# Kernel optimization log

Hardware: AMD Instinct MI355X
Metric: run time of the kernel (lower is better)

Reference implementation:

```python
"""Hybrid chunk-causal streaming-encoder trunk (2 layers) with parallel head groups.

Each layer:
  h = RMSNorm(x)
  z = h @ W_in  (one combined projection; columns partitioned into
      [FoX q | FoX k | FoX v | FoX forget logits | Diff q | Diff k | Diff v])
  group A: forgetting attention (FoX), 8 heads x 64, strictly causal per frame,
           logit[t,s] += sum_{s<j<=t} log sigmoid(w_f.x_j + b_f)
  group B: differential attention, 4 heads (two 64-dim softmax maps per head,
           128-dim values), block-causal chunk mask, T5 relative-position bias
           (shared table) on both maps, per-head RMSNorm * (1 - lambda_init)
  x = x + concat(A, B) @ W_out
  x = x + relu(RMSNorm(x) @ W1)^2 @ W2
Final RMSNorm.

Inputs: x (BATCH, SEQ, D_MODEL) float32 plus parameters. Output: (BATCH, SEQ, D_MODEL).
"""
import math
import jax, jax.numpy as jnp
from jax import lax
import numpy as np

D_MODEL = 1024
BATCH = 2
SEQ = 16384
DEPTH = 2

CHUNK = 64
QBLK = 128
FOX_HEADS = 8
FOX_HEAD_DIM = 64
FOX_WIDTH = FOX_HEADS * FOX_HEAD_DIM
DIFF_HEADS = 4
DIFF_HEAD_DIM = 64
DIFF_V_DIM = 2 * DIFF_HEAD_DIM
DIFF_WIDTH = DIFF_HEADS * DIFF_V_DIM
DIFF_QK_WIDTH = DIFF_HEADS * 2 * DIFF_HEAD_DIM
MIX_WIDTH = FOX_WIDTH + DIFF_WIDTH
IN_COLS = 3 * FOX_WIDTH + FOX_HEADS + 2 * DIFF_QK_WIDTH + DIFF_WIDTH
D_FF = 4 * D_MODEL
N_BUCKETS = 32
MAX_DISTANCE = 128
NORM_EPS = 1e-5
SUBLN_EPS = 1e-5
FORGET_BIAS_INIT = 4.0


def rmsnorm(x, g, eps=NORM_EPS):
    xf = x.astype(jnp.float32)
    y = xf * lax.rsqrt(jnp.mean(xf * xf, axis=-1, keepdims=True) + eps)
    return (y * g.astype(jnp.float32)).astype(x.dtype)


def t5_bucket(rel):
    """Bidirectional T5 bucketing of rel = key_pos - query_pos into N_BUCKETS."""
    half = N_BUCKETS // 2
    max_exact = half // 2
    ret = jnp.where(rel > 0, half, 0)
    n = jnp.abs(rel)
    nf = jnp.maximum(n, 1).astype(jnp.float32)
    large = max_exact + (jnp.log(nf / max_exact) / math.log(MAX_DISTANCE / max_exact)
                         * (half - max_exact)).astype(jnp.int32)
    large = jnp.minimum(large, half - 1)
    return ret + jnp.where(n < max_exact, n, large)


def to_blocks(t):
    b, h, s = t.shape[:3]
    t = t.reshape((b, h, s // QBLK, QBLK) + t.shape[3:])
    return jnp.moveaxis(t, 2, 0)


def from_blocks(t):
    nb, b, h, qb, d = t.shape
    return jnp.moveaxis(t, 0, 2).reshape(b, h, nb * qb, d)


def fox_attention(q, k, v, logf):
    """Forgetting attention. q,k,v: (B,H,S,dh); logf: (B,H,S) float32 log forget gates."""
    s_len = q.shape[2]
    scale = 1.0 / math.sqrt(q.shape[-1])
    c = jnp.cumsum(logf, axis=-1)
    kpos = jnp.arange(s_len)
    nb = s_len // QBLK

    def body(args):
        i, qb, cb = args
        qpos = i * QBLK + jnp.arange(QBLK)
        s = jnp.einsum('bhqd,bhkd->bhqk', qb, k).astype(jnp.float32) * scale
        s = s + cb[..., :, None] - c[..., None, :]
        mask = kpos[None, :] <= qpos[:, None]
        s = jnp.where(mask, s, -jnp.inf)
        p = jax.nn.softmax(s, axis=-1)
        return jnp.einsum('bhqk,bhkd->bhqd', p.astype(v.dtype), v)

    out = lax.map(body, (jnp.arange(nb), to_blocks(q), to_blocks(c)))
    return from_blocks(out)


def diff_attention(q1, q2, k1, k2, v, lam, table):
    """Differential attention with T5 bias and block-causal chunk mask.
    q*,k*: (B,H,S,d); v: (B,H,S,2d); lam: scalar float32; table: (N_BUCKETS,H)."""
    s_len = q1.shape[2]
    scale = 1.0 / math.sqrt(q1.shape[-1])
    kpos = jnp.arange(s_len)
    nb = s_len // QBLK
    tab = table.astype(jnp.float32)

    def body(args):
        i, q1b, q2b = args
        qpos = i * QBLK + jnp.arange(QBLK)
        rel = kpos[None, :] - qpos[:, None]
        bias = jnp.moveaxis(tab[t5_bucket(rel)], -1, 0)
        mask = (kpos // CHUNK)[None, :] <= (qpos // CHUNK)[:, None]

        def probs(qb, kk):
            s = jnp.einsum('bhqd,bhkd->bhqk', qb, kk).astype(jnp.float32) * scale + bias
            return jax.nn.softmax(jnp.where(mask, s, -jnp.inf), axis=-1)

        p = probs(q1b, k1) - lam * probs(q2b, k2)
        return jnp.einsum('bhqk,bhkd->bhqd', p.astype(v.dtype), v)

    out = lax.map(body, (jnp.arange(nb), to_blocks(q1), to_blocks(q2)))
    return from_blocks(out)


def setup_inputs(seed: int = 0) -> dict:
    key = jax.random.key(seed)
    ks = jax.random.split(key, 16)
    nrm = jax.random.normal
    f32 = jnp.float32
    return {
        "x": nrm(ks[0], (BATCH, SEQ, D_MODEL), f32),
        "w_in": nrm(ks[1], (DEPTH, D_MODEL, IN_COLS), f32) * D_MODEL ** -0.5,
        "b_f": FORGET_BIAS_INIT + 0.1 * nrm(ks[2], (DEPTH, FOX_HEADS), f32),
        "lambda_q1": 0.1 * nrm(ks[3], (DEPTH, DIFF_HEAD_DIM), f32),
        "lambda_k1": 0.1 * nrm(ks[4], (DEPTH, DIFF_HEAD_DIM), f32),
        "lambda_q2": 0.1 * nrm(ks[5], (DEPTH, DIFF_HEAD_DIM), f32),
        "lambda_k2": 0.1 * nrm(ks[6], (DEPTH, DIFF_HEAD_DIM), f32),
        "subln_g": 1.0 + 0.02 * nrm(ks[7], (DEPTH, DIFF_V_DIM), f32),
        "w_out": nrm(ks[8], (DEPTH, MIX_WIDTH, D_MODEL), f32) * MIX_WIDTH ** -0.5,
        "norm_attn_g": 1.0 + 0.02 * nrm(ks[9], (DEPTH, D_MODEL), f32),
        "norm_mlp_g": 1.0 + 0.02 * nrm(ks[10], (DEPTH, D_MODEL), f32),
        "w_mlp_in": nrm(ks[11], (DEPTH, D_MODEL, D_FF), f32) * D_MODEL ** -0.5,
        "w_mlp_out": nrm(ks[12], (DEPTH, D_FF, D_MODEL), f32) * D_FF ** -0.5,
        "rel_bias_table": 0.5 * nrm(ks[13], (N_BUCKETS, DIFF_HEADS), f32),
        "final_norm_g": 1.0 + 0.02 * nrm(ks[14], (D_MODEL,), f32),
    }


def reference(x, w_in, b_f, lambda_q1, lambda_k1, lambda_q2, lambda_k2, subln_g,
              w_out, norm_attn_g, norm_mlp_g, w_mlp_in, w_mlp_out,
              rel_bias_table, final_norm_g):
    B, S, _ = x.shape
    splits = np.cumsum([FOX_WIDTH, FOX_WIDTH, FOX_WIDTH, FOX_HEADS,
                        DIFF_QK_WIDTH, DIFF_QK_WIDTH])

    def heads(t, h):
        return t.reshape(B, S, h, -1).transpose(0, 2, 1, 3)

    for l in range(DEPTH):
        h = rmsnorm(x, norm_attn_g[l])
        z = h @ w_in[l]
        fq, fk, fv, ff, dq, dk, dv = jnp.split(z, splits, axis=-1)

        logf = jax.nn.log_sigmoid(ff.astype(jnp.float32) + b_f[l].astype(jnp.float32))
        logf = logf.transpose(0, 2, 1)
        fox_out = fox_attention(heads(fq, FOX_HEADS), heads(fk, FOX_HEADS),
                                heads(fv, FOX_HEADS), logf)
        fox_out = fox_out.transpose(0, 2, 1, 3).reshape(B, S, FOX_WIDTH)

        dq = dq.reshape(B, S, DIFF_HEADS, 2, DIFF_HEAD_DIM)
        dk = dk.reshape(B, S, DIFF_HEADS, 2, DIFF_HEAD_DIM)
        q1 = dq[..., 0, :].transpose(0, 2, 1, 3)
        q2 = dq[..., 1, :].transpose(0, 2, 1, 3)
        k1 = dk[..., 0, :].transpose(0, 2, 1, 3)
        k2 = dk[..., 1, :].transpose(0, 2, 1, 3)
        vv = heads(dv, DIFF_HEADS)
        lambda_init = 0.8 - 0.6 * math.exp(-0.3 * l)
        lam = (jnp.exp(jnp.sum(lambda_q1[l].astype(jnp.float32) * lambda_k1[l].astype(jnp.float32)))
               - jnp.exp(jnp.sum(lambda_q2[l].astype(jnp.float32) * lambda_k2[l].astype(jnp.float32)))
               + lambda_init)
        d_out = diff_attention(q1, q2, k1, k2, vv, lam, rel_bias_table)
        d_out = rmsnorm(d_out, subln_g[l], SUBLN_EPS) * (1.0 - lambda_init)
        d_out = d_out.transpose(0, 2, 1, 3).reshape(B, S, DIFF_WIDTH)

        mixed = jnp.concatenate([fox_out, d_out], axis=-1)
        x = x + mixed @ w_out[l]

        h = rmsnorm(x, norm_mlp_g[l])
        x = x + jnp.square(jax.nn.relu(h @ w_mlp_in[l])) @ w_mlp_out[l]

    return rmsnorm(x, final_norm_g)
```

## Files before the change

kernel.hip:

```cpp
#include <hip/hip_runtime.h>
#include <cstdio>
#include <cstdint>
__device__ __forceinline__ float shx(float v, int k, int lane) { return __builtin_bit_cast(float, __builtin_amdgcn_ds_bpermute((lane ^ k) << 2, __builtin_bit_cast(int, v))); }
__device__ __forceinline__ float shl_(float v, int src, int lane) { (void)lane; return __builtin_bit_cast(float, __builtin_amdgcn_ds_bpermute(src << 2, __builtin_bit_cast(int, v))); }
namespace pg8 {
#define PG8_LAS __attribute__((address_space(3)))
typedef unsigned short bf16_t;
typedef short bf16x8 __attribute__((ext_vector_type(8)));
typedef float f32x4 __attribute__((ext_vector_type(4)));
typedef unsigned u32x4 __attribute__((ext_vector_type(4)));
constexpr int BM = 256, BK = 64, HALF = 128, HTB = HALF * BK * 2  , STAGE_BYTES = 8 * HTB, NXCD = 8, WGM = 8;

__host__ __device__ __forceinline__ int lds_byte(int r, int c) { const int st = (r >> 4) * 2 + (c >> 5), rr = r & 15, cc = c & 31, ob = rr * 64 + cc * 2; return st * 1024 + (ob ^ (((ob >> 9) & 1) << 5)); }
__host__ __device__ __forceinline__ void stage_rc(int b, int& R, int& C) { const int st = b / 1024, sb = b % 1024, swz = sb ^ (((sb >> 9) & 1) << 5); R = (st >> 1) * 16 + swz / 64; C = (st & 1) * 32 + (swz % 64) / 2; }
__host__ __device__ __forceinline__ int perm32(int rho) { const int n = rho >> 4, i = rho & 15; return 8 * (i >> 2) + 4 * n + (i & 3); }

struct Unit { int pm, pn; };
struct Gemm { const bf16_t* A; const bf16_t* Bt; int M, N, K; };

struct StaticOrder {
    int nM, nN, nwg, G, c;
    __host__ __device__ void init(int M, int N, int G_, int c_) { nM = M / BM; nN = N / BM; nwg = nM * nN; G = G_; c = c_; }
    __host__ __device__ bool next(int i, Unit& u) const {
        const long L = (long)i * G + c; if (L >= nwg) return false;
// ... 17 lines not shown
    static constexpr bool PERM = true, AFTER_DRAIN = false;
    bf16_t* Z; const PG8_LAS float* rtab;     const float* ssq; const float* bf; float* logf2; unsigned* nrm;
    __device__ __forceinline__ void operator()(const f32x4 (&acc)[2][2][4][2], const Unit& u, int wr, int wc, int fr, int fq, int ui) const {
        const int row0 = u.pm * BM + wr * 64 + fr;
        float rs[2][4];
#pragma unroll
        for (int ai = 0; ai < 2; ++ai)
#pragma unroll
            for (int m = 0; m < 4; ++m) rs[ai][m] = rtab[ui * 256 + wr * 64 + fr + ai * HALF + m * 16];
        if (u.pn < 12) {
            const float sc = (u.pn < 2 || u.pn == 6 || u.pn == 7) ? QC2 : 1.f;
            const int col0 = u.pn * BM + wc * 32 + 8 * fq;
#pragma unroll
            for (int ai = 0; ai < 2; ++ai)
#pragma unroll
                for (int m = 0; m < 4; ++m) { bf16_t* rowp = Z + (size_t)(row0 + ai * HALF + m * 16) * ZPITCH + col0; const float s = rs[ai][m] * sc;
#pragma unroll
                    for (int bj = 0; bj < 2; ++bj) { const f32x4 v0 = acc[ai][bj][m][0] * s, v1 = acc[ai][bj][m][1] * s; u32x4 w;
                        w.x = cvt_pk_bf16(v0[0], v0[1]); w.y = cvt_pk_bf16(v0[2], v0[3]); w.z = cvt_pk_bf16(v1[0], v1[1]); w.w = cvt_pk_bf16(v1[2], v1[3]);
                        *(u32x4*)(rowp + bj * HALF) = w; } }
            if ((u.pn >= 2 && u.pn < 4) || (u.pn >= 6 && u.pn < 10)) {
                const int which = u.pn < 4 ? (u.pn >> 1) : 2 + ((u.pn - 6) >> 1);
                float mx[2] = {0.f, 0.f};
#pragma unroll
                for (int ai = 0; ai < 2; ++ai)
#pragma unroll
                    for (int m = 0; m < 4; ++m) { const float s = rs[ai][m] * sc;
#pragma unroll
                        for (int bj = 0; bj < 2; ++bj) { const f32x4 v0 = acc[ai][bj][m][0] * s, v1 = acc[ai][bj][m][1] * s;
                            float p = (v0[0] * v0[0] + v0[1] * v0[1]) + (v0[2] * v0[2] + v0[3] * v0[3]) + (v1[0] * v1[0] + v1[1] * v1[1]) + (v1[2] * v1[2] + v1[3] * v1[3]);
                            p += shx(p, 16, fr + 16 * fq); p += shx(p, 32, fr + 16 * fq); mx[bj] = fmaxf(mx[bj], p); } }
#pragma unroll
                for (int bj = 0; bj < 2; ++bj) { float m = mx[bj]; { const int ln = fr + 16 * fq; m = fmaxf(m, shx(m, 1, ln)); m = fmaxf(m, shx(m, 2, ln)); m = fmaxf(m, shx(m, 4, ln)); m = fmaxf(m, shx(m, 8, ln)); }
                    if (fr == 0 && fq == 0) atomicMax(nrm + (((which * 2 + (u.pm >> 6)) * 8 + (u.pn & 1) * 4 + bj * 2 + (wc >> 1)) * 2 + (wc & 1)), __float_as_uint(m)); }
            }
        } else if (wc == 0 && fq == 0) {
#pragma unroll
            for (int ai = 0; ai < 2; ++ai)
#pragma unroll
                for (int m = 0; m < 4; ++m) { const int row = row0 + ai * HALF + m * 16, b = row / SEQ_, s = row % SEQ_; const float r = rs[ai][m];
#pragma unroll
                    for (int j = 0; j < 8; ++j) { const float a = (j < 4) ? acc[ai][0][m][0][j & 3] : acc[ai][0][m][1][j & 3]; const float z = a * r + bf[j];
                        const float ls = fminf(z, 0.f) - log1pf(expf(-fabsf(z)));
                        logf2[(size_t)(b * 8 + j) * SEQ_ + s] = ls * 1.4426950408889634f; } }
        }
    }
};
struct EpiRelu2 {
    static constexpr bool PERM = true, AFTER_DRAIN = false;
    bf16_t* H; const PG8_LAS float* rtab;
    __device__ __forceinline__ void operator()(const f32x4 (&acc)[2][2][4][2], const Unit& u, int wr, int wc, int fr, int fq, int ui) const {
        const int row0 = u.pm * BM + wr * 64 + fr, col0 = u.pn * BM + wc * 32 + 8 * fq;
#pragma unroll
        for (int ai = 0; ai < 2; ++ai)
#pragma unroll
            for (int m = 0; m < 4; ++m) { const int row = row0 + ai * HALF + m * 16; const float s = rtab[ui * 256 + wr * 64 + fr + ai * HALF + m * 16]; bf16_t* rowp = H + (size_t)row * 4096 + col0;
#pragma unroll
                for (int bj = 0; bj < 2; ++bj) { f32x4 v0 = acc[ai][bj][m][0] * s, v1 = acc[ai][bj][m][1] * s;
#pragma unroll
                    for (int e = 0; e < 4; ++e) { const float a = fmaxf(v0[e], 0.f), b = fmaxf(v1[e], 0.f); v0[e] = a * a; v1[e] = b * b; }
                    u32x4 w; w.x = cvt_pk_bf16(v0[0], v0[1]); w.y = cvt_pk_bf16(v0[2], v0[3]); w.z = cvt_pk_bf16(v1[0], v1[1]); w.w = cvt_pk_bf16(v1[2], v1[3]);
                    *(u32x4*)(rowp + bj * HALF) = w; } }
    }
};
struct EpiResid {
    static constexpr bool PERM = false, AFTER_DRAIN = false;
    bf16_t* xb; float* ssq; PG8_LAS float* P;
    __device__ __forceinline__ void operator()(const f32x4 (&acc)[2][2][4][2], const Unit& u, int wr, int wc, int fr, int fq, int) const {
        const int col0 = u.pn * BM + wc * 32 + 4 * fq;
#pragma unroll
        for (int ai = 0; ai < 2; ++ai)
#pragma unroll
            for (int m = 0; m < 4; ++m) { const int r = ai * HALF + wr * 64 + m * 16 + fr; const size_t off = (size_t)(u.pm * BM + r) * 1024 + col0; float s = 0.f;
#pragma unroll
                for (int bj = 0; bj < 2; ++bj)
#pragma unroll
                    for (int n = 0; n < 2; ++n) { const u32x2 bw = *(const u32x2*)(xb + off + bj * HALF + n * 16);
                        const f32x4 b = {__builtin_bit_cast(float, bw.x << 16), __builtin_bit_cast(float, bw.x & 0xffff0000u), __builtin_bit_cast(float, bw.y << 16), __builtin_bit_cast(float, bw.y & 0xffff0000u)};
                        const f32x4 v = b + acc[ai][bj][m][n];
                        u32x2 w; w.x = cvt_pk_bf16(v[0], v[1]); w.y = cvt_pk_bf16(v[2], v[3]); *(u32x2*)(xb + off + bj * HALF + n * 16) = w;
                        s += (v[0] * v[0] + v[1] * v[1]) + (v[2] * v[2] + v[3] * v[3]); }
                s += shx(s, 16, fr + 16 * fq); s += shx(s, 32, fr + 16 * fq);
                if (fq == 0) P[r * 4 + wc] = s;
                }
        asm volatile("s_waitcnt lgkmcnt(0)\n\ts_barrier" ::: "memory");
        int tid = threadIdx.x; asm volatile("" : "+v"(tid));
        if (tid < 256) { const f32x4 p = *(const PG8_LAS f32x4*)(P + tid * 4); ssq[(size_t)(u.pm * BM + tid) * 4 + u.pn] = (p[0] + p[1]) + (p[2] + p[3]); }
        asm volatile("s_waitcnt lgkmcnt(0)" ::: "memory");
    }
};
template <class Epi, class Sched, bool ALIGN_EPI = false, bool SP2 = false>
__device__ __forceinline__ void gemm_phase(PG8_LAS unsigned char* lds, const Gemm g, const Sched& S, const Epi& E) {
    int tid_ = threadIdx.x; asm volatile("" : "+v"(tid_));
    const int tid = tid_, wid = __builtin_amdgcn_readfirstlane(tid >> 6), lane = tid & 63, wr = wid >> 2, wc = wid & 3, fr = lane & 15, fq = lane >> 4;
    const int K = g.K, nt = K / BK;
    unsigned voffA[2], voffB[2];
#pragma unroll
    for (int i = 0; i < 2; ++i) { int R, C; stage_rc(tid * 16 + i * 8192, R, C); const int Rb = Epi::PERM ? ((R & ~31) + perm32(R & 31)) : R;
        voffA[i] = (unsigned)(R * K + C) * 2u; voffB[i] = (unsigned)(Rb * K + C) * 2u; }
    const size_t kstep = (size_t)(BK * 2);
    const size_t hstep = (size_t)HALF * K * 2;
    const size_t tstep = 2 * hstep;
    const unsigned ldsw = (unsigned)wid * 1024u;
    const int aoff = lds_byte(wr * 64 + fr, fq * 8), boff = lds_byte(wc * 32 + fr, fq * 8);
#define PG8_SA(b, h) (((b) * 2 + (h)) * HTB)
#define PG8_SB(b, h) ((4 + (b) * 2 + (h)) * HTB)
#define PG8_STAGE(bufoff, gbase, voff) do { _Pragma("unroll") for (int _i = 0; _i < 2; ++_i) \
        __builtin_amdgcn_global_load_lds((const unsigned*)((const char*)(gbase) + (voff)[_i]), (PG8_LAS unsigned*)(lds + (bufoff) + ldsw + _i * 8192), 16, 0, 0); } while (0)
#define PG8_LDA(dst, b, h) do { _Pragma("unroll") for (int m = 0; m < 4; ++m) _Pragma("unroll") for (int k = 0; k < 2; ++k) dst[m][k] = *(const PG8_LAS bf16x8*)(lds + PG8_SA(b, h) + aoff + m * 2048 + k * 1024); } while (0)
#define PG8_LDB(dst, b, h) do { _Pragma("unroll") for (int n = 0; n < 2; ++n) _Pragma("unroll") for (int k = 0; k < 2; ++k) dst[n][k] = *(const PG8_LAS bf16x8*)(lds + PG8_SB(b, h) + boff + n * 2048 + k * 1024); } while (0)
#define PG8_MMA(ai, bj, At, Bt) do { __builtin_amdgcn_s_setprio(1); _Pragma("unroll") for (int m = 0; m < 4; ++m) _Pragma("unroll") for (int n = 0; n < 2; ++n) _Pragma("unroll") for (int k = 0; k < 2; ++k) \
        acc[ai][bj][m][n] = __builtin_amdgcn_mfma_f32_16x16x32_bf16(Bt[n][k], At[m][k], acc[ai][bj][m][n], 0, 0, 0); __builtin_amdgcn_s_setprio(0); } while (0)
#define PG8_WAIT_V(n) asm volatile("s_waitcnt vmcnt(" #n ")" ::: "memory")
#define PG8_WAIT_L(n) asm volatile("s_waitcnt lgkmcnt(" #n ")" ::: "memory")
#define PG8_BAR __builtin_amdgcn_s_barrier()
#define PG8_SCHED __builtin_amdgcn_sched_barrier(0)
    Unit cur, nxt; int ui = 0;
    if (!S.next(0, cur)) return;
    f32x4 acc[2][2][4][2];
#pragma unroll
    for (int a = 0; a < 2; ++a)
#pragma unroll
        for (int b = 0; b < 2; ++b)
#pragma unroll
            for (int m = 0; m < 4; ++m)
#pragma unroll
                for (int n = 0; n < 2; ++n) acc[a][b][m][n] = (f32x4){0.f, 0.f, 0.f, 0.f};
    bf16x8 At[4][2], B0[2][2], B1[2][2];
    const char* cA = (const char*)g.A + (size_t)cur.pm * tstep; const char* cB = (const char*)g.Bt + (size_t)cur.pn * tstep;
    S.a_ready(cur);
    if constexpr (SP2) {
        PG8_STAGE(PG8_SB(0, 0), cB, voffB); PG8_STAGE(PG8_SB(0, 1), cB + hstep, voffB); PG8_STAGE(PG8_SA(0, 0), cA, voffA); PG8_STAGE(PG8_SA(0, 1), cA + hstep, voffA);
        if (wr == 1) PG8_BAR;
        PG8_WAIT_V(2); PG8_BAR;
        PG8_STAGE(PG8_SB(1, 0), cB + kstep, voffB); PG8_STAGE(PG8_SA(1, 0), cA + kstep, voffA); PG8_STAGE(PG8_SB(1, 1), cB + hstep + kstep, voffB);
        PG8_WAIT_V(6); PG8_BAR;
    } else {
        PG8_STAGE(PG8_SB(0, 0), cB, voffB); PG8_STAGE(PG8_SA(0, 0), cA, voffA); PG8_STAGE(PG8_SB(0, 1), cB + hstep, voffB); PG8_STAGE(PG8_SA(0, 1), cA + hstep, voffA);
        if (wr == 1) PG8_BAR;
        PG8_WAIT_V(4); PG8_BAR;
        PG8_STAGE(PG8_SB(1, 0), cB + kstep, voffB); PG8_STAGE(PG8_SA(1, 0), cA + kstep, voffA); PG8_STAGE(PG8_SB(1, 1), cB + hstep + kstep, voffB);
        PG8_WAIT_V(6); PG8_BAR;
    }
    for (;;) {
        const bool has_next = S.next(ui + 1, nxt);
        const char* nA = has_next ? (const char*)g.A + (size_t)nxt.pm * tstep : cA; const char* nB = has_next ? (const char*)g.Bt + (size_t)nxt.pn * tstep : cB;
        for (int t = 0; t < nt; t += 2) {
            const bool last = (t == nt - 2);
            const char* a1 = cA + (size_t)(t + 1) * kstep;
            const char* a2 = last ? nA : cA + (size_t)(t + 2) * kstep; const char* b2 = last ? nB : cB + (size_t)(t + 2) * kstep;
            const char* a3 = a2 + kstep; const char* b3 = b2 + kstep;
            if (last && has_next) S.a_ready(nxt);
            if constexpr (SP2) {
            PG8_LDB(B0, 0, 0); PG8_LDB(B1, 0, 1); PG8_SCHED; PG8_LDA(At, 0, 0); PG8_STAGE(PG8_SA(1, 1), a1 + hstep, voffA);
            PG8_WAIT_V(8); PG8_WAIT_L(0); PG8_BAR; PG8_MMA(0, 0, At, B0); PG8_MMA(0, 1, At, B1); PG8_BAR; PG8_SCHED;
            PG8_LDA(At, 0, 1); PG8_STAGE(PG8_SB(0, 0), b2, voffB); PG8_STAGE(PG8_SB(0, 1), b2 + hstep, voffB); PG8_STAGE(PG8_SA(0, 0), a2, voffA);
            PG8_WAIT_V(8); PG8_WAIT_L(0); PG8_BAR; PG8_MMA(1, 0, At, B0); PG8_MMA(1, 1, At, B1); PG8_BAR; PG8_SCHED;
            PG8_LDB(B0, 1, 0); PG8_LDB(B1, 1, 1); PG8_SCHED; PG8_LDA(At, 1, 0); PG8_STAGE(PG8_SA(0, 1), a2 + hstep, voffA);
            PG8_WAIT_V(8); PG8_WAIT_L(0); PG8_BAR; PG8_MMA(0, 0, At, B0); PG8_MMA(0, 1, At, B1); PG8_BAR; PG8_SCHED;
            PG8_LDA(At, 1, 1); PG8_STAGE(PG8_SB(1, 0), b3, voffB); PG8_STAGE(PG8_SB(1, 1), b3 + hstep, voffB); PG8_STAGE(PG8_SA(1, 0), a3, voffA);
            PG8_WAIT_V(8); PG8_WAIT_L(0); PG8_BAR; PG8_MMA(1, 0, At, B0); PG8_MMA(1, 1, At, B1); PG8_BAR; PG8_SCHED;
            } else {
            PG8_LDB(B0, 0, 0); PG8_SCHED; PG8_LDA(At, 0, 0); PG8_STAGE(PG8_SA(1, 1), a1 + hstep, voffA);
            PG8_WAIT_L(8); PG8_BAR; PG8_WAIT_L(0); PG8_MMA(0, 0, At, B0); PG8_BAR; PG8_SCHED;
            PG8_LDB(B1, 0, 1); PG8_STAGE(PG8_SB(0, 0), b2, voffB);
            PG8_BAR; PG8_WAIT_L(0); PG8_MMA(0, 1, At, B1); PG8_BAR;
            PG8_LDA(At, 0, 1); PG8_STAGE(PG8_SA(0, 0), a2, voffA);
// ... 504 lines not shown
  const int ch=lane&15; float ga[8];
  #pragma unroll
  for(int j=0;j<8;++j)ga[j]=g[ch*8+j];
  #pragma unroll
  for(int i=0;i<8;++i){ const int row=i*4+(lane>>4);
    const u32x4 a=*(const u32x4*)(st+row*128+ch*8);
    float va[8];
    #pragma unroll
    for(int j=0;j<4;++j){ va[2*j]=__uint_as_float(a[j]<<16); va[2*j+1]=__uint_as_float(a[j]&0xffff0000u); }
    float ss=0.f;
    #pragma unroll
    for(int j=0;j<8;++j)ss+=va[j]*va[j];
    ss+=shx(ss,1,lane);ss+=shx(ss,2,lane);ss+=shx(ss,4,lane);ss+=shx(ss,8,lane);
    const float r=osc/sqrtf(ss*(1.f/128.f)+1e-5f);
    u32x4 oa;
    #pragma unroll
    for(int j=0;j<4;++j)oa[j]=cvtpk_s(va[2*j]*r*ga[2*j],va[2*j+1]*r*ga[2*j+1]);
    *(u32x4*)(Ow+(long)row*OP+ch*8)=oa; }
}
template<int THRL> __device__ __forceinline__ void attn_phase(char*lds,const AttnParams&P){
  const int tid=threadIdx.x; const int wid=__builtin_amdgcn_readfirstlane(tid>>6);
  volatile ldsu*qw=(volatile ldsu*)(lds_cptr)lds+LDS_AUX/4;
  #define GRAB(dst) do{ if(tid==0){ *qw=atomicAdd(P.counter,1u); } FULL_BAR(); dst=__builtin_amdgcn_readfirstlane((int)*qw); }while(0)
  int idx; GRAB(idx);
  while(ATT_SEL_DIFF&&idx<512){ const int qb=63-(idx>>3),bh=idx&7,b=bh>>2,h=bh&3;
    const bf16*zb=P.Z+(long)b*SEQ*ZP;
    diff_table(P.tab,h,lds);
    float bmax=0.f;
    for(int i=0;i<32;++i)bmax=fmaxf(bmax,fabsf(P.tab[i*4+h]-P.tab[60+h])*LOG2E);
    for(int mp=0;mp<2;++mp){
      const unsigned*nq=P.nrm+((2*2+b)*8+2*h+mp)*2,*nk=P.nrm+((3*2+b)*8+2*h+mp)*2;
      const float nq2=__uint_as_float(nq[0])+__uint_as_float(nq[1]),nk2=__uint_as_float(nk[0])+__uint_as_float(nk[1]);
      const float bound=1.02f*sqrtf(nq2*nk2)+bmax;
      const int fast=__builtin_amdgcn_readfirstlane(bound<60.f?1:0);
      if(fast) attn_unit2<THRL,true>(qb,zb+1536+h*128+mp*64,zb+2048+h*128+mp*64,zb+2560+h*128,lds,mp?2:1,P.lam);
      else     attn_unit2<THRL,false>(qb,zb+1536+h*128+mp*64,zb+2048+h*128+mp*64,zb+2560+h*128,lds,mp?2:1,P.lam); }
    diff_finish(P.MIX+((long)b*SEQ+qb*QB+wid*QBLK)*OP+512+h*128,P.subg,P.osc,lds);
    GRAB(idx);
  }
  while(ATT_SEL_FOX&&idx<1536){ const int j=idx-512,qb=63-(j>>4),bh=j&15,b=bh>>3,h=bh&7;
    const bf16*zb=P.Z+(long)b*SEQ*ZP;
    fox_scan(P.logf2+(long)(b*8+h)*SEQ,256*(qb+1),lds);
    { int tid_=threadIdx.x; asm volatile("":"+v"(tid_)); const int ln=tid_&63,row=tid_>>1,hf=tid_&1;
      const u32x4*qp=(const u32x4*)(zb+h*64+(long)(256*qb+row)*ZP+hf*32),*kp=(const u32x4*)(zb+512+h*64+(long)(256*qb+row)*ZP+hf*32);
      float dot=0.f,qq=0.f;
      #pragma unroll
      for(int i=0;i<4;++i){ const u32x4 a=qp[i],c=kp[i];
        #pragma unroll
        for(int j=0;j<4;++j){ const float q0_=__uint_as_float(a[j]<<16),q1_=__uint_as_float(a[j]&0xffff0000u),k0_=__uint_as_float(c[j]<<16),k1_=__uint_as_float(c[j]&0xffff0000u);
          dot+=q0_*k0_+q1_*k1_; qq+=q0_*q0_+q1_*q1_; } }
      dot+=shx(dot,1,ln); qq+=shx(qq,1,ln);
      #pragma unroll
      for(int o=2;o<64;o<<=1){ dot=fminf(dot,shx(dot,o,ln)); qq=fmaxf(qq,shx(qq,o,ln)); }
      ldsf*st=(ldsf*)(lds_cptr)lds+(LDS_AUX+128)/4; if(ln==0){ st[wid]=dot; st[8+wid]=qq; } }
    FULL_BAR();
    int kt0=0,fastfox=0;
    { const unsigned*nk=P.nrm+((1*2+b)*8+h)*2; cldsf*st=(cldsf*)(lds_cptr)lds+(LDS_AUX+128)/4;
      float dmin=st[0],nq2=st[8];
      #pragma unroll
      for(int w=1;w<8;++w){ dmin=fminf(dmin,st[w]); nq2=fmaxf(nq2,st[8+w]); }
      const float nk2=__uint_as_float(nk[0])+__uint_as_float(nk[1]);
      const float nqk=1.02f*sqrtf(nq2*nk2); fastfox=__builtin_amdgcn_readfirstlane(nqk<60.f?1:0);
      const float thr=nqk-dmin+32.5f;
      cldsf*csl=(cldsf*)(lds_cptr)lds+LDS_CS/4; const float cq=csl[256*qb];
      int lo_=0,hi_=4*qb;
      while(lo_<hi_){ const int mid=(lo_+hi_)>>1; if(csl[64*mid+63]-cq>thr)lo_=mid+1; else hi_=mid; }
      kt0=__builtin_amdgcn_readfirstlane(lo_)&~1; }
    if(fastfox) attn_unit<0,2*THRL,true>(qb,kt0,zb+h*64,zb+512+h*64,zb+1024+h*64,P.MIX+(long)b*SEQ*OP+h*64,lds,0,LDS_OST,0.f);
    else        attn_unit<0,2*THRL,false>(qb,kt0,zb+h*64,zb+512+h*64,zb+1024+h*64,P.MIX+(long)b*SEQ*OP+h*64,lds,0,LDS_OST,0.f);
    GRAB(idx);
  }
  #undef GRAB
}
#undef FULL_BAR
#undef SBAR
#undef WAIT_BAR
}
#include <hip/hip_cooperative_groups.h>
namespace cg = cooperative_groups;
#ifndef MK_ONE_LAUNCH
#define MK_ONE_LAUNCH 1
#endif
constexpr int NWAVES = 8;
constexpr int BATCH = 2, T = 16384, D = 1024, FF = 4096, M = BATCH * T, NIN = 3328, NINSRC = 3080, DEPTH = 2;
constexpr size_t MiB = 1u << 20;
constexpr size_t WS_CTL = 0, CTL_ZERO_BYTES = 65536;
constexpr int CW_BAR = 4096, CW_NRM = 1024;
constexpr size_t WS_WIN = 2 * MiB, WIN_BYTES = (size_t)NIN * D * 2;
constexpr size_t WS_WO = 16 * MiB, WO_BYTES = (size_t)D * D * 2;
constexpr size_t WS_W1 = 20 * MiB, W1_BYTES = (size_t)D * FF * 2;
constexpr size_t WS_W2 = 36 * MiB, W2_BYTES = (size_t)D * FF * 2;
constexpr size_t WS_SSQ = 52 * MiB;
constexpr size_t WS_DUMP = 56 * MiB;
constexpr size_t WS_LOGF = 54 * MiB;
constexpr size_t WS_XB = 64 * MiB;
constexpr size_t WS_MIX = 128 * MiB;
constexpr size_t WS_Z = 192 * MiB;
constexpr size_t WS_H = 128 * MiB;
constexpr size_t WS_END = 384 * MiB;
static_assert(WS_WIN + 2 * WIN_BYTES <= WS_WO && WS_WO + 2 * WO_BYTES <= WS_W1 && WS_W1 + 2 * W1_BYTES <= WS_W2 && WS_W2 + 2 * W2_BYTES <= WS_SSQ, "ws map");
static_assert(WS_H + (size_t)M * FF * 2 <= WS_END && WS_Z + (size_t)M * 3072 * 2 <= WS_END, "ws map 2");
constexpr int RING_BYTES = 131072, EPI_LDS_OFF = RING_BYTES;
constexpr int PARAM_OFF = (attn_body::LDS_TOTAL > RING_BYTES + 4096) ? attn_body::LDS_TOTAL : RING_BYTES + 4096;
constexpr int XB_ST_OFF = PARAM_OFF + 192;
constexpr int LDS_BYTES = PARAM_OFF + 256;
constexpr int RTAB_OFF = RING_BYTES + 4096 + 256;
static_assert(RTAB_OFF + 8 * 256 * 4 <= PARAM_OFF, "rstd table");
static_assert(LDS_BYTES <= 160 * 1024, "LDS");

#define LAS __attribute__((address_space(3)))
typedef unsigned short bf16;
typedef unsigned v4u __attribute__((ext_vector_type(4)));
typedef float f32x4 __attribute__((ext_vector_type(4)));
__device__ __forceinline__ unsigned f2bf(float f) { unsigned u = __builtin_bit_cast(unsigned, f); return (u + 0x7fffu + ((u >> 16) & 1u)) >> 16; }
__device__ __forceinline__ unsigned pk2(float lo, float hi) { return f2bf(lo) | (f2bf(hi) << 16); }
__device__ __forceinline__ float wave_sum(float v, int lane) {
#pragma unroll
    for (int o = 1; o < 64; o <<= 1) v += shx(v, o, lane);
    return v;
}
template <bool MAPIN>
__device__ __forceinline__ void p0_transpose_item(const float* W, int K, int Nsrc, int nblk, const float* gain, bf16* WT, LAS float* scr, int item, int lane) {
    const int kb = item / nblk, nb = item % nblk, k0 = 64 * kb, n0 = 32 * nb;
    const int ch = lane & 7, rr = lane >> 3;
    const int nn = n0 + 4 * ch;
    int src = nn; if (MAPIN) src = nn < 1536 ? nn : (nn < 3072 ? nn + 8 : (nn < 3080 ? nn - 1536 : -1));
    f32x4 v[8];
#pragma unroll
    for (int i = 0; i < 8; ++i) { const int kk = 8 * i + rr; v[i] = (f32x4){0.f, 0.f, 0.f, 0.f}; if (src >= 0) v[i] = *(const f32x4*)(W + (size_t)(k0 + kk) * Nsrc + src); }
#pragma unroll
    for (int i = 0; i < 8; ++i) { const int kk = 8 * i + rr; f32x4 w = v[i]; if (gain) w = w * gain[k0 + kk];
        scr[kk * 33 + 4 * ch + 0] = w[0]; scr[kk * 33 + 4 * ch + 1] = w[1]; scr[kk * 33 + 4 * ch + 2] = w[2]; scr[kk * 33 + 4 * ch + 3] = w[3]; }
    asm volatile("s_waitcnt lgkmcnt(0)" ::: "memory");
    const int c = lane & 7;
#pragma unroll
    for (int j = 0; j < 4; ++j) { const int n = (lane >> 3) + 8 * j; const LAS float* s = scr + (8 * c) * 33 + n;
        v4u o; o.x = pk2(s[0 * 33], s[1 * 33]); o.y = pk2(s[2 * 33], s[3 * 33]); o.z = pk2(s[4 * 33], s[5 * 33]); o.w = pk2(s[6 * 33], s[7 * 33]);
        *(v4u*)(WT + (size_t)(n0 + n) * K + k0 + 8 * c) = o; }
    asm volatile("s_waitcnt lgkmcnt(0)" ::: "memory");
}

#define XB_TMO      128
#define XB_XCNT(j)  (256  + 64 * (j))
#define XB_XSUB(j)  (1280 + 64 * (j))
#define XB_XGEN(j)  (2304 + 64 * (j))
#define XB_TOP      3328
#define XB_TOPGEN   3392
#define XCD_BAR_WORDS 3456
#define XB_SPIN_CAP (1u << 18)

__device__ __forceinline__ unsigned xb_ld(unsigned* p)              { return __hip_atomic_load(p, __ATOMIC_RELAXED, __HIP_MEMORY_SCOPE_AGENT); }
__device__ __forceinline__ unsigned xb_add(unsigned* p, unsigned v) { return __hip_atomic_fetch_add(p, v, __ATOMIC_RELAXED, __HIP_MEMORY_SCOPE_AGENT); }
__device__ __forceinline__ unsigned xb_xcc_id() { return (unsigned)__builtin_amdgcn_s_getreg((3 << 11) | 20) & 0xFu; }
#define XB_SPIN(cond, bar) do { unsigned _sp = 0; while (cond) { __builtin_amdgcn_s_sleep(1); \
    if ((++_sp & 255u) == 0u) { if (xb_ld(&(bar)[XB_TMO])) break; if (_sp > XB_SPIN_CAP) { atomicAdd(&(bar)[XB_TMO], 1u); break; } } } } while (0)

struct XcdBarrier {
    unsigned* bar; unsigned x;
    volatile LAS unsigned* st;
};

__device__ __forceinline__ XcdBarrier xcd_barrier_post(unsigned* bar, volatile LAS unsigned* st) {
    XcdBarrier b; b.bar = bar; b.x = xb_xcc_id(); b.st = st;
    if (threadIdx.x == 0) (void)xb_add(&bar[XB_XCNT(b.x)], 1u);
    return b;
}
__device__ __forceinline__ void xcd_barrier_complete(unsigned* bar, unsigned x, unsigned& nloc, unsigned& nx) {
    const unsigned G = gridDim.x * gridDim.y * gridDim.z;
    unsigned sum, cnt, mine, sp = 0u;
    for (;;) {
        sum = 0u; cnt = 0u; mine = 0u;
#pragma unroll
        for (unsigned j = 0; j < 16; ++j) { const unsigned c = xb_ld(&bar[XB_XCNT(j)]); sum += c; cnt += (c > 0u) ? 1u : 0u; mine = (j == x) ? c : mine; }
        if (sum == G) break;
        __builtin_amdgcn_s_sleep(1);
        if ((++sp & 255u) == 0u) { if (xb_ld(&bar[XB_TMO])) break; if (sp > XB_SPIN_CAP) { atomicAdd(&bar[XB_TMO], 1u); break; } }
    }
    nloc = mine > 0u ? mine : 1u; nx = cnt > 0u ? cnt : 1u;
}

__device__ __forceinline__ void xcd_barrier(const XcdBarrier& b) {
    asm volatile("s_waitcnt vmcnt(0)" ::: "memory");
    __syncthreads();
    if (threadIdx.x == 0) {
        unsigned* bar = b.bar;
        __builtin_amdgcn_s_waitcnt(0);
        unsigned nloc = b.st[0], nx = b.st[1];
        if (nloc == 0u) { xcd_barrier_complete(bar, b.x, nloc, nx); b.st[0] = nloc; b.st[1] = nx; }
        const unsigned old = xb_add(&bar[XB_XSUB(b.x)], 1u);
        const unsigned gen = old / nloc;
        if (old + 1u == (gen + 1u) * nloc) {
            __builtin_amdgcn_fence(__ATOMIC_RELEASE, "agent");
            asm volatile("s_waitcnt vmcnt(0)" ::: "memory");
            const unsigned og = xb_add(&bar[XB_TOP], 1u);
            const unsigned tg = og / nx;
            if (og + 1u == (tg + 1u) * nx) xb_add(&bar[XB_TOPGEN], 1u);
            else XB_SPIN(xb_ld(&bar[XB_TOPGEN]) == tg, bar);
            __builtin_amdgcn_fence(__ATOMIC_ACQUIRE, "agent");
            xb_add(&bar[XB_XGEN(b.x)], 1u);
            asm volatile("s_waitcnt vmcnt(0)" ::: "memory");
        } else {
            XB_SPIN(xb_ld(&bar[XB_XGEN(b.x)]) == gen, bar);
            __builtin_amdgcn_fence(__ATOMIC_ACQUIRE, "agent");
            asm volatile("s_waitcnt vmcnt(0)" ::: "memory");
        }
    }
    __syncthreads();
}

__device__ __forceinline__ int opqv(int v) { asm volatile("" : "+v"(v)); return v; }
__device__ __forceinline__ int opq(int v) { asm volatile("" : "+s"(v)); return v; }
__device__ __forceinline__ const float* ldprm(LAS unsigned char* l, int i) {
    volatile LAS unsigned* p = (volatile LAS unsigned*)(l + PARAM_OFF) + 2 * i; unsigned a = p[0], b = p[1];
    a = __builtin_amdgcn_readfirstlane(a); b = __builtin_amdgcn_readfirstlane(b);
    return (const float*)(const __attribute__((address_space(1))) float*)(((unsigned long long)b << 32) | a);
}
struct Args { const float* in[15]; float* out; unsigned char* ws; int ph_lo, ph_hi; };
__global__ void __launch_bounds__(NWAVES * 64, 2) fwd_megakernel(Args args) {
    extern __shared__ __attribute__((aligned(16))) unsigned char lds[];
    LAS unsigned char* ldsl = (LAS unsigned char*)lds;
    const int tid = threadIdx.x, wave = __builtin_amdgcn_readfirstlane(tid >> 6);
#define lane (opqv((int)threadIdx.x) & 63)
    const int G = gridDim.x;
    if (tid == 0) { volatile LAS unsigned long long* pp = (volatile LAS unsigned long long*)(ldsl + PARAM_OFF);
#pragma unroll
        for (int i = 0; i < 15; ++i) pp[i] = (unsigned long long)args.in[i];
        pp[15] = (unsigned long long)args.out; pp[16] = (unsigned long long)args.ws;
        ((volatile LAS unsigned*)(ldsl + XB_ST_OFF))[0] = 0u; ((volatile LAS unsigned*)(ldsl + XB_ST_OFF))[1] = 0u; }
    __syncthreads();
    (void)xcd_barrier_post((unsigned*)(args.ws + WS_CTL) + CW_BAR, (volatile LAS unsigned*)(ldsl + XB_ST_OFF));
#define INP(i) ldprm(ldsl, (i))
#define OUTP ((float*)ldprm(ldsl, 15))
#define WSP ((unsigned char*)ldprm(ldsl, 16))
#define XB ((bf16*)(ws + WS_XB))
#define MIX ((bf16*)(ws + WS_MIX))
#define Z ((bf16*)(ws + WS_Z))
#define HB ((bf16*)(ws + WS_H))
#define SSQ ((float*)(ws + WS_SSQ))
#define LOGF ((float*)(ws + WS_LOGF))
    const int lo = args.ph_lo, hi = args.ph_hi;
#ifndef PHMASK
#define PHMASK 0xfff
#endif
#define IN(k) (((PHMASK >> ((k) > 5 && (k) < 11 ? (k) - 5 : (k))) & 1) && lo <= (k) && (k) < hi)
#ifndef DUPMASK
#define DUPMASK 0
#endif
#define REPS(bit) ((((DUPMASK) >> (bit)) & 1) + 1)
#define SEAM(k) do { if (IN(k) && IN((k) + 1)) { if (lo < 0) cg::this_grid().sync(); else { XcdBarrier xb_; xb_.bar = (unsigned*)(WSP + WS_CTL) + CW_BAR; xb_.x = xb_xcc_id(); xb_.st = (volatile LAS unsigned*)(ldsl + XB_ST_OFF); xcd_barrier(xb_); } } } while (0)

    if (IN(0)) {
        LAS float* scr = (LAS float*)(ldsl + wave * 16384); unsigned char* ws = WSP; const float* x_in = INP(0);
        const float *w_in = INP(1), *w_out = INP(8), *g_att = INP(9), *g_mlp = INP(10), *w_1 = INP(11), *w_2 = INP(12);
        const int gw = blockIdx.x * NWAVES + wave, NGW = G * NWAVES;
        constexpr int I_IN = (D / 64) * (NIN / 32), I_O = (D / 64) * (D / 32), I_1 = (D / 64) * (FF / 32), I_2 = (FF / 64) * (D / 32), I_L = I_IN + I_O + I_1 + I_2;
        for (int it = gw; it < DEPTH * I_L; it += NGW) {
            const int l = it / I_L; int r = it % I_L;
            if (r < I_IN) { p0_transpose_item<true>(w_in + (size_t)l * D * NINSRC, D, NINSRC, NIN / 32, g_att + l * D, (bf16*)(ws + WS_WIN + l * WIN_BYTES), scr, r, lane); continue; } r -= I_IN;
            if (r < I_O) { p0_transpose_item<false>(w_out + (size_t)l * D * D, D, D, D / 32, nullptr, (bf16*)(ws + WS_WO + l * WO_BYTES), scr, r, lane); continue; } r -= I_O;
            if (r < I_1) { p0_transpose_item<false>(w_1 + (size_t)l * D * FF, D, FF, FF / 32, g_mlp + l * D, (bf16*)(ws + WS_W1 + l * W1_BYTES), scr, r, lane); continue; } r -= I_1;
            p0_transpose_item<false>(w_2 + (size_t)l * FF * D, FF, D, D / 32, nullptr, (bf16*)(ws + WS_W2 + l * W2_BYTES), scr, r, lane);
        }
        for (int m0 = gw * 4; m0 < M; m0 += NGW * 4) {
            const int ln = lane; f32x4 v[4][4]; float s[4];
#pragma unroll
            for (int q = 0; q < 4; ++q) { const f32x4* xr = (const f32x4*)(x_in + (size_t)(m0 + q) * D) + ln;
#pragma unroll
                for (int j = 0; j < 4; ++j) v[q][j] = xr[64 * j]; }
#pragma unroll
            for (int q = 0; q < 4; ++q) { float a = 0.f;
#pragma unroll
                for (int j = 0; j < 4; ++j) a += (v[q][j][0] * v[q][j][0] + v[q][j][1] * v[q][j][1]) + (v[q][j][2] * v[q][j][2] + v[q][j][3] * v[q][j][3]);
                s[q] = wave_sum(a, ln); }
#pragma unroll
            for (int q = 0; q < 4; ++q) { unsigned long long* o8 = (unsigned long long*)(XB + (size_t)(m0 + q) * D) + ln;
#pragma unroll
                for (int j = 0; j < 4; ++j) o8[64 * j] = (unsigned long long)pk2(v[q][j][0], v[q][j][1]) | ((unsigned long long)pk2(v[q][j][2], v[q][j][3]) << 32);
                if (ln == 0) *(f32x4*)(SSQ + (size_t)(m0 + q) * 4) = (f32x4){s[q], 0.f, 0.f, 0.f}; }
        }
    }
    SEAM(0);
    for (int l = 0; l < DEPTH; ++l) {
        const int pb = 1 + 5 * l;
        for (int rp = 0; rp < REPS(1); ++rp) { if (rp) cg::this_grid().sync();
        if (IN(pb)) { unsigned char* ws = WSP;
            pg8::Gemm g{XB, (const bf16*)(ws + WS_WIN + l * WIN_BYTES), M, 3072, D}; pg8::StaticOrder S; S.init(M, 3072, G, opq((int)blockIdx.x));
            { LAS float* rt = (LAS float*)(ldsl + RTAB_OFF); pg8::Unit uu;
              for (int i = (opqv((int)threadIdx.x) >> 8); S.next(i, uu); i += 2) { const int r = opqv((int)threadIdx.x) & 255; rt[i * 256 + r] = pg8::row_rstd(SSQ, uu.pm * 256 + r); }
              __syncthreads(); }
            pg8::EpiInProj E{Z, (const LAS float*)(ldsl + RTAB_OFF), SSQ, INP(2) + l * 8, LOGF, (unsigned*)(ws + WS_CTL) + CW_NRM + 128 * l};
            pg8::gemm_phase<pg8::EpiInProj, pg8::StaticOrder, true, true>(ldsl, g, S, E);
            { const int ln = lane, row = ln & 15, quad = ln >> 4; const float* bfp = INP(2) + l * 8; const bf16* wf = (const bf16*)(ws + WS_WIN + l * WIN_BYTES) + (size_t)(3072 + row) * D + quad * 8;
              for (int rb = opq((int)blockIdx.x) * NWAVES + wave; rb < M / 16; rb += G * NWAVES) {
                const int m0 = rb * 16; const bf16* ap = XB + (size_t)(m0 + row) * D + quad * 8; pg8::f32x4 acc = {0.f, 0.f, 0.f, 0.f};
#pragma unroll 8
                for (int k0 = 0; k0 < D; k0 += 32) acc = __builtin_amdgcn_mfma_f32_16x16x32_bf16(*(const pg8::bf16x8*)(ap + k0), *(const pg8::bf16x8*)(wf + k0), acc, 0, 0, 0);
                if (row < 8) {
#pragma unroll
                    for (int rg = 0; rg < 4; ++rg) { const int m = m0 + quad * 4 + rg; const float z = acc[rg] * pg8::row_rstd(SSQ, m) + bfp[row];
                        const float ls = fminf(z, 0.f) - log1pf(expf(-fabsf(z)));
                        LOGF[(size_t)((m >> 14) * 8 + row) * T + (m & (T - 1))] = ls * 1.4426950408889634f; } } } }
        } }
        SEAM(pb);
        for (int rp = 0; rp < REPS(2); ++rp) { if (rp) cg::this_grid().sync();
        if (IN(pb + 1)) { unsigned char* ws = WSP;
            float d1 = INP(3)[l * 64 + lane] * INP(4)[l * 64 + lane], d2 = INP(5)[l * 64 + lane] * INP(6)[l * 64 + lane];
            d1 = wave_sum(d1, lane); d2 = wave_sum(d2, lane);
            const float li = 0.8f - 0.6f * expf(-0.3f * (float)l);
            attn_body::AttnParams P{(const attn_body::bf16*)Z, (attn_body::bf16*)MIX, LOGF, INP(13), INP(7) + l * 128, (unsigned*)(ws + WS_CTL) + 64 * (1 + l) + 16 * rp, (const unsigned*)(ws + WS_CTL) + CW_NRM + 128 * l, expf(d1) - expf(d2) + li, 1.0f - li};
            attn_body::attn_phase<8>((char*)lds, P);
        } }
        SEAM(pb + 1);
        if (IN(pb + 2)) { unsigned char* ws = WSP; float* out = OUTP;
            pg8::Gemm g{MIX, (const bf16*)(ws + WS_WO + l * WO_BYTES), M, D, D}; pg8::StaticOrder S; S.init(M, D, G, opq((int)blockIdx.x));
            pg8::EpiResid E{XB, SSQ, (LAS float*)(ldsl + EPI_LDS_OFF)};
            pg8::gemm_phase<pg8::EpiResid, pg8::StaticOrder, true, true>(ldsl, g, S, E);
        }
        SEAM(pb + 2);
        for (int rp = 0; rp < REPS(4); ++rp) { if (rp) cg::this_grid().sync();
        if (IN(pb + 3)) { unsigned char* ws = WSP;
            pg8::Gemm g{XB, (const bf16*)(ws + WS_W1 + l * W1_BYTES), M, FF, D}; pg8::StaticOrder S; S.init(M, FF, G, opq((int)blockIdx.x));
            { LAS float* rt = (LAS float*)(ldsl + RTAB_OFF); pg8::Unit uu;
              for (int i = (opqv((int)threadIdx.x) >> 8); S.next(i, uu); i += 2) { const int r = opqv((int)threadIdx.x) & 255; rt[i * 256 + r] = pg8::row_rstd(SSQ, uu.pm * 256 + r); }
              __syncthreads(); }
            pg8::EpiRelu2 E{HB, (const LAS float*)(ldsl + RTAB_OFF)};
            pg8::gemm_phase<pg8::EpiRelu2, pg8::StaticOrder, true, true>(ldsl, g, S, E);
        } }
        SEAM(pb + 3);
        if (IN(pb + 4)) { unsigned char* ws = WSP; float* out = OUTP;
            pg8::Gemm g{HB, (const bf16*)(ws + WS_W2 + l * W2_BYTES), M, D, FF}; pg8::StaticOrder S; S.init(M, D, G, opq((int)blockIdx.x));
            pg8::EpiResid E{XB, SSQ, (LAS float*)(ldsl + EPI_LDS_OFF)};
            pg8::gemm_phase<pg8::EpiResid, pg8::StaticOrder, true, true>(ldsl, g, S, E);
        }
        SEAM(pb + 4);
    }
    if (IN(11)) { float* out = OUTP; unsigned char* ws = WSP;
        const int gw = blockIdx.x * NWAVES + wave, NGW = G * NWAVES; const int ln = lane;
        f32x4 gv[2][2];
#pragma unroll
        for (int j = 0; j < 2; ++j) { gv[j][0] = *(const f32x4*)(INP(14) + 8 * (ln + 64 * j)); gv[j][1] = *(const f32x4*)(INP(14) + 8 * (ln + 64 * j) + 4); }
        for (int m0 = gw * 4; m0 < M; m0 += NGW * 4) {
            v4u v[4][2]; f32x4 q[4];
#pragma unroll
            for (int r = 0; r < 4; ++r) { const v4u* xr = (const v4u*)(XB + (size_t)(m0 + r) * D) + ln; v[r][0] = xr[0]; v[r][1] = xr[64]; q[r] = *(const f32x4*)(SSQ + (size_t)(m0 + r) * 4); }
#pragma unroll
            for (int r = 0; r < 4; ++r) { const float rs = 1.0f / sqrtf(((q[r][0] + q[r][1]) + (q[r][2] + q[r][3])) * (1.0f / D) + 1e-5f);
#pragma unroll
                for (int j = 0; j < 2; ++j) { const v4u w = v[r][j];
                    const f32x4 a = {__builtin_bit_cast(float, w.x << 16), __builtin_bit_cast(float, w.x & 0xffff0000u), __builtin_bit_cast(float, w.y << 16), __builtin_bit_cast(float, w.y & 0xffff0000u)};
                    const f32x4 b = {__builtin_bit_cast(float, w.z << 16), __builtin_bit_cast(float, w.z & 0xffff0000u), __builtin_bit_cast(float, w.w << 16), __builtin_bit_cast(float, w.w & 0xffff0000u)};
                    f32x4* o = (f32x4*)(out + (size_t)(m0 + r) * D + 8 * (ln + 64 * j)); o[0] = a * rs * gv[j][0]; o[1] = b * rs * gv[j][1]; } }
        }
    }
#undef IN
#undef SEAM
}

extern "C" void kernel_launch(void* const* d_in, const int* in_sizes, int n_in, void* d_out, int out_size, void* d_ws, size_t ws_size, hipStream_t stream) {
    static int grid = 0;
    if (grid == 0) {
        if (n_in != 15 || in_sizes[0] != M * D || out_size != M * D || ws_size < WS_END) { fprintf(stderr, "kernel_launch: unexpected shapes / workspace (n_in %d, ws %zu)\n", n_in, ws_size); grid = -1; return; }
        int dev = 0, cus = 0, per_cu = 0;
        hipGetDevice(&dev); hipDeviceGetAttribute(&cus, hipDeviceAttributeMultiprocessorCount, dev);
        if (hipFuncSetAttribute((const void*)fwd_megakernel, hipFuncAttributeMaxDynamicSharedMemorySize, LDS_BYTES) != hipSuccess) { fprintf(stderr, "kernel_launch: hipFuncSetAttribute failed\n"); grid = -1; return; }
        hipOccupancyMaxActiveBlocksPerMultiprocessor(&per_cu, (const void*)fwd_megakernel, NWAVES * 64, LDS_BYTES);
        (void)hipGetLastError();
        if (per_cu < 1) per_cu = 1;
        grid = cus * per_cu;
        fprintf(stderr, "kernel_launch: grid %d (%d CUs x %d)\n", grid, cus, per_cu);
    }
    if (grid < 0) return;
    hipMemsetAsync((char*)d_ws + WS_CTL, 0, CTL_ZERO_BYTES, stream);
    Args a{};
    for (int i = 0; i < 15; ++i) a.in[i] = (const float*)d_in[i];
    a.out = (float*)d_out; a.ws = (unsigned char*)d_ws;
#if MK_ONE_LAUNCH
    a.ph_lo = 0; a.ph_hi = 12;
    void* kargs[] = {&a};
    hipError_t e = hipLaunchCooperativeKernel((const void*)fwd_megakernel, dim3(grid), dim3(NWAVES * 64), kargs, LDS_BYTES, stream);
    if (e != hipSuccess) fprintf(stderr, "cooperative launch failed: %s (grid %d)\n", hipGetErrorString(e), grid);
#else
    for (int p = 0; p < 12; ++p) { a.ph_lo = p; a.ph_hi = p + 1; hipLaunchKernelGGL(fwd_megakernel, dim3(grid), dim3(NWAVES * 64), LDS_BYTES, stream, a); }
#endif
}
```

Baseline: 3.668 ms.

## Split MLP into row halves so the hidden activation stays cache-resident

The two MLP GEMMs (W1 with relu², then W2 with the residual add) now run over M/MSPLIT row slices, with an XCD barrier after each GEMM. Each up-projection slice writes a hidden buffer small enough that the down-projection can read it back from the last-level cache instead of DRAM. The cost is extra grid barriers and a smaller GEMM per phase, which can leave more tail imbalance. Several loop indices are also made wave-uniform with readfirstlane, and a compiler memory barrier is added in the residual epilogue.

Result: no change. 3.608 ms (median of 2 runs) (-1.6%).

```diff
diff --git a/kernel.hip b/kernel.hip
--- a/kernel.hip
+++ b/kernel.hip
@@ -123,7 +123,7 @@
                         s += (v[0] * v[0] + v[1] * v[1]) + (v[2] * v[2] + v[3] * v[3]); }
                 s += shx(s, 16, fr + 16 * fq); s += shx(s, 32, fr + 16 * fq);
                 if (fq == 0) P[r * 4 + wc] = s;
-                }
+                if (m == 3) asm volatile("" ::: "memory"); }
         asm volatile("s_waitcnt lgkmcnt(0)\n\ts_barrier" ::: "memory");
         int tid = threadIdx.x; asm volatile("" : "+v"(tid));
         if (tid < 256) { const f32x4 p = *(const PG8_LAS f32x4*)(P + tid * 4); ssq[(size_t)(u.pm * BM + tid) * 4 + u.pn] = (p[0] + p[1]) + (p[2] + p[3]); }
@@ -794,6 +794,10 @@
 #define MK_ONE_LAUNCH 1
 #endif
 constexpr int NWAVES = 8;
+#ifndef MK_MSPLIT
+#define MK_MSPLIT 2
+#endif
+constexpr int MSPLIT = MK_MSPLIT;
 constexpr int BATCH = 2, T = 16384, D = 1024, FF = 4096, M = BATCH * T, NIN = 3328, NINSRC = 3080, DEPTH = 2;
 constexpr size_t MiB = 1u << 20;
 constexpr size_t WS_CTL = 0, CTL_ZERO_BYTES = 65536;
@@ -833,7 +837,7 @@
 }
 template <bool MAPIN>
 __device__ __forceinline__ void p0_transpose_item(const float* W, int K, int Nsrc, int nblk, const float* gain, bf16* WT, LAS float* scr, int item, int lane) {
-    const int kb = item / nblk, nb = item % nblk, k0 = 64 * kb, n0 = 32 * nb;
+    const int kb = __builtin_amdgcn_readfirstlane(item / nblk), nb = __builtin_amdgcn_readfirstlane(item % nblk), k0 = 64 * kb, n0 = 32 * nb;
     const int ch = lane & 7, rr = lane >> 3;
     const int nn = n0 + 4 * ch;
     int src = nn; if (MAPIN) src = nn < 1536 ? nn : (nn < 3072 ? nn + 8 : (nn < 3080 ? nn - 1536 : -1));
@@ -959,6 +963,7 @@
 #define DUPMASK 0
 #endif
 #define REPS(bit) ((((DUPMASK) >> (bit)) & 1) + 1)
+#define XBAR() do { XcdBarrier xb_; xb_.bar = (unsigned*)(WSP + WS_CTL) + CW_BAR; xb_.x = xb_xcc_id(); xb_.st = (volatile LAS unsigned*)(ldsl + XB_ST_OFF); xcd_barrier(xb_); } while (0)
 #define SEAM(k) do { if (IN(k) && IN((k) + 1)) { if (lo < 0) cg::this_grid().sync(); else { XcdBarrier xb_; xb_.bar = (unsigned*)(WSP + WS_CTL) + CW_BAR; xb_.x = xb_xcc_id(); xb_.st = (volatile LAS unsigned*)(ldsl + XB_ST_OFF); xcd_barrier(xb_); } } } while (0)
 
     if (IN(0)) {
@@ -967,7 +972,7 @@
         const int gw = blockIdx.x * NWAVES + wave, NGW = G * NWAVES;
         constexpr int I_IN = (D / 64) * (NIN / 32), I_O = (D / 64) * (D / 32), I_1 = (D / 64) * (FF / 32), I_2 = (FF / 64) * (D / 32), I_L = I_IN + I_O + I_1 + I_2;
         for (int it = gw; it < DEPTH * I_L; it += NGW) {
-            const int l = it / I_L; int r = it % I_L;
+            const int l = __builtin_amdgcn_readfirstlane(it / I_L); int r = __builtin_amdgcn_readfirstlane(it % I_L);
             if (r < I_IN) { p0_transpose_item<true>(w_in + (size_t)l * D * NINSRC, D, NINSRC, NIN / 32, g_att + l * D, (bf16*)(ws + WS_WIN + l * WIN_BYTES), scr, r, lane); continue; } r -= I_IN;
             if (r < I_O) { p0_transpose_item<false>(w_out + (size_t)l * D * D, D, D, D / 32, nullptr, (bf16*)(ws + WS_WO + l * WO_BYTES), scr, r, lane); continue; } r -= I_O;
             if (r < I_1) { p0_transpose_item<false>(w_1 + (size_t)l * D * FF, D, FF, FF / 32, g_mlp + l * D, (bf16*)(ws + WS_W1 + l * W1_BYTES), scr, r, lane); continue; } r -= I_1;
@@ -998,7 +1003,7 @@
         if (IN(pb)) { unsigned char* ws = WSP;
             pg8::Gemm g{XB, (const bf16*)(ws + WS_WIN + l * WIN_BYTES), M, 3072, D}; pg8::StaticOrder S; S.init(M, 3072, G, opq((int)blockIdx.x));
             { LAS float* rt = (LAS float*)(ldsl + RTAB_OFF); pg8::Unit uu;
-              for (int i = (opqv((int)threadIdx.x) >> 8); S.next(i, uu); i += 2) { const int r = opqv((int)threadIdx.x) & 255; rt[i * 256 + r] = pg8::row_rstd(SSQ, uu.pm * 256 + r); }
+              for (int i = __builtin_amdgcn_readfirstlane(opqv((int)threadIdx.x) >> 8); S.next(i, uu); i += 2) { const int r = opqv((int)threadIdx.x) & 255; rt[i * 256 + r] = pg8::row_rstd(SSQ, uu.pm * 256 + r); }
               __syncthreads(); }
             pg8::EpiInProj E{Z, (const LAS float*)(ldsl + RTAB_OFF), SSQ, INP(2) + l * 8, LOGF, (unsigned*)(ws + WS_CTL) + CW_NRM + 128 * l};
             pg8::gemm_phase<pg8::EpiInProj, pg8::StaticOrder, true, true>(ldsl, g, S, E);
@@ -1029,22 +1034,21 @@
             pg8::gemm_phase<pg8::EpiResid, pg8::StaticOrder, true, true>(ldsl, g, S, E);
         }
         SEAM(pb + 2);
-        for (int rp = 0; rp < REPS(4); ++rp) { if (rp) cg::this_grid().sync();
-        if (IN(pb + 3)) { unsigned char* ws = WSP;
-            pg8::Gemm g{XB, (const bf16*)(ws + WS_W1 + l * W1_BYTES), M, FF, D}; pg8::StaticOrder S; S.init(M, FF, G, opq((int)blockIdx.x));
-            { LAS float* rt = (LAS float*)(ldsl + RTAB_OFF); pg8::Unit uu;
-              for (int i = (opqv((int)threadIdx.x) >> 8); S.next(i, uu); i += 2) { const int r = opqv((int)threadIdx.x) & 255; rt[i * 256 + r] = pg8::row_rstd(SSQ, uu.pm * 256 + r); }
-              __syncthreads(); }
-            pg8::EpiRelu2 E{HB, (const LAS float*)(ldsl + RTAB_OFF)};
-            pg8::gemm_phase<pg8::EpiRelu2, pg8::StaticOrder, true, true>(ldsl, g, S, E);
-        } }
-        SEAM(pb + 3);
-        if (IN(pb + 4)) { unsigned char* ws = WSP; float* out = OUTP;
-            pg8::Gemm g{HB, (const bf16*)(ws + WS_W2 + l * W2_BYTES), M, D, FF}; pg8::StaticOrder S; S.init(M, D, G, opq((int)blockIdx.x));
-            pg8::EpiResid E{XB, SSQ, (LAS float*)(ldsl + EPI_LDS_OFF)};
-            pg8::gemm_phase<pg8::EpiResid, pg8::StaticOrder, true, true>(ldsl, g, S, E);
+        if (IN(pb + 3)) {
+            for (int hf = 0; hf < MSPLIT; ++hf) { unsigned char* ws = WSP; const size_t r0 = (size_t)opq(hf * (M / MSPLIT));
+                { pg8::Gemm g{XB + r0 * D, (const bf16*)(ws + WS_W1 + l * W1_BYTES), M / MSPLIT, FF, D}; pg8::StaticOrder S; S.init(M / MSPLIT, FF, G, opq((int)blockIdx.x));
+                  { LAS float* rt = (LAS float*)(ldsl + RTAB_OFF); pg8::Unit uu;
+                    for (int i = __builtin_amdgcn_readfirstlane(opqv((int)threadIdx.x) >> 8); S.next(i, uu); i += 2) { const int r = opqv((int)threadIdx.x) & 255; rt[i * 256 + r] = pg8::row_rstd(SSQ + r0 * 4, uu.pm * 256 + r); }
+                    __syncthreads(); }
+                  pg8::EpiRelu2 E{HB, (const LAS float*)(ldsl + RTAB_OFF)};
+                  pg8::gemm_phase<pg8::EpiRelu2, pg8::StaticOrder, true, true>(ldsl, g, S, E); }
+                XBAR();
+                { pg8::Gemm g{HB, (const bf16*)(ws + WS_W2 + l * W2_BYTES), M / MSPLIT, D, FF}; pg8::StaticOrder S; S.init(M / MSPLIT, D, G, opq((int)blockIdx.x));
+                  pg8::EpiResid E{XB + r0 * D, SSQ + r0 * 4, (LAS float*)(ldsl + EPI_LDS_OFF)};
+                  pg8::gemm_phase<pg8::EpiResid, pg8::StaticOrder, true, true>(ldsl, g, S, E); }
+                XBAR();
+            }
         }
-        SEAM(pb + 4);
     }
     if (IN(11)) { float* out = OUTP; unsigned char* ws = WSP;
         const int gw = blockIdx.x * NWAVES + wave, NGW = G * NWAVES; const int ln = lane;
@@ -1066,6 +1070,7 @@
     }
 #undef IN
 #undef SEAM
+#undef XBAR
 }
 
 extern "C" void kernel_launch(void* const* d_in, const int* in_sizes, int n_in, void* d_out, int out_size, void* d_ws, size_t ws_size, hipStream_t stream) {
```
